# Kernel optimization log

Hardware: AMD Instinct MI355X
Metric: run time of the kernel (lower is better)

The kernel has to match this reference:

```python
"""Hybrid bidirectional encoder trunk (DEPTH layers, one shared residual stream).

Per layer l, with conditioning c (BATCH, D_MODEL):
  (sh1, sc1, g1, sh2, sc2, g2) = silu(c) @ ada_w[l] + ada_b[l]
  h   = RMSNorm(x) * (1 + sc1) + sh1
  P   = h @ w_in[l]  -> [q_latent | kv_latent | k_rope | dilated q,k,v | gate_a | gate_b]
  y_a = MLA(q_latent, kv_latent, k_rope)            (8 heads, bidirectional, rotary)
  y_b = DilatedWindowAttention(dilated q,k,v)       (8 heads, 3 (window, dilation) patterns, T5 bias)
  x   = x + g1 * ( (sigmoid(gate_a) * (y_a @ Wa) + sigmoid(gate_b) * (y_b @ Wb)) @ w_out )
  h   = RMSNorm(x) * (1 + sc2) + sh2
  x   = x + g2 * SwiGLU(h)
Inputs: x (BATCH, SEQ, D_MODEL) f32, c (BATCH, D_MODEL) f32, positions (BATCH, SEQ) int32, weights.
Output: (BATCH, SEQ, D_MODEL).
"""
import math
import jax, jax.numpy as jnp
from jax import lax
import numpy as np

D_MODEL = 1024
BATCH = 16
SEQ = 4096
DEPTH = 4

MLA_HEADS = 8
MLA_Q_LORA = 256
MLA_KV_LORA = 128
MLA_NOPE = 64
MLA_ROPE = 32
MLA_V = 64
MLA_QK = MLA_NOPE + MLA_ROPE
ROPE_THETA = 10000.0
Q_BLOCK = 128
DIL_HEADS = 8
DIL_HEAD_DIM = 64
DIL_PATTERNS = ((128, 1), (512, 4), (2048, 16))
REL_BUCKETS = 32
REL_MAX_DIST = 1024
FFN_HIDDEN = -(-8 * D_MODEL // (3 * 256)) * 256
EPS = 1e-6
NEG_INF = -1e30
IN_SIZES = (MLA_Q_LORA, MLA_KV_LORA, MLA_ROPE, 3 * DIL_HEADS * DIL_HEAD_DIM, D_MODEL, D_MODEL)
IN_COLS = sum(IN_SIZES)
IN_SPLIT = tuple(int(s) for s in np.cumsum(IN_SIZES)[:-1])


def rmsnorm(x, g):
    x32 = x.astype(jnp.float32)
    r = lax.rsqrt(jnp.mean(x32 * x32, axis=-1, keepdims=True) + EPS)
    return (x32 * r).astype(x.dtype) * g


def modulate(h, shift, scale):
    return h * (1.0 + scale[:, None, :]) + shift[:, None, :]


def rope_tables(positions, dtype):
    half = MLA_ROPE // 2
    inv = ROPE_THETA ** (-jnp.arange(half, dtype=jnp.float32) / half)
    ang = positions.astype(jnp.float32)[..., None] * inv
    return jnp.cos(ang)[:, :, None, :].astype(dtype), jnp.sin(ang)[:, :, None, :].astype(dtype)


def apply_rope(x, cos, sin):
    half = x.shape[-1] // 2
    x1, x2 = x[..., :half], x[..., half:]
    return jnp.concatenate([x1 * cos - x2 * sin, x2 * cos + x1 * sin], axis=-1)


def t5_bucket(rel):
    nb = REL_BUCKETS // 2
    max_exact = nb // 2
    ret = jnp.where(rel > 0, nb, 0)
    n = jnp.abs(rel)
    nf = jnp.maximum(n, 1).astype(jnp.float32)
    large = max_exact + (jnp.log(nf / max_exact) / math.log(REL_MAX_DIST / max_exact) * (nb - max_exact)).astype(jnp.int32)
    large = jnp.minimum(large, nb - 1)
    return ret + jnp.where(n < max_exact, n, large)


def mla_attention(q_c, kv_c, k_rope, cos, sin, q_a_norm, w_q_b, kv_a_norm, w_kv_b, q_norm, k_norm):
    B, S, _ = q_c.shape
    q = (rmsnorm(q_c, q_a_norm) @ w_q_b).reshape(B, S, MLA_HEADS, MLA_QK)
    kv = (rmsnorm(kv_c, kv_a_norm) @ w_kv_b).reshape(B, S, MLA_HEADS, MLA_NOPE + MLA_V)
    k_nope, v = kv[..., :MLA_NOPE], kv[..., MLA_NOPE:]
    k = jnp.concatenate([k_nope, jnp.broadcast_to(k_rope[:, :, None, :], (B, S, MLA_HEADS, MLA_ROPE))], axis=-1)
    q = rmsnorm(q, q_norm)
    k = rmsnorm(k, k_norm)
    q = jnp.concatenate([q[..., :MLA_NOPE], apply_rope(q[..., MLA_NOPE:], cos, sin)], axis=-1)
    k = jnp.concatenate([k[..., :MLA_NOPE], apply_rope(k[..., MLA_NOPE:], cos, sin)], axis=-1)
    scale = MLA_QK ** -0.5
    n_blk = S // Q_BLOCK
    qb = q.reshape(B, n_blk, Q_BLOCK, MLA_HEADS, MLA_QK).transpose(1, 0, 2, 3, 4)

    def attend(qi):
        s = jnp.einsum('bqhd,bkhd->bhqk', qi, k).astype(jnp.float32) * scale
        p = jax.nn.softmax(s, axis=-1).astype(v.dtype)
        return jnp.einsum('bhqk,bkhd->bqhd', p, v)

    o = lax.map(attend, qb)
    return o.transpose(1, 0, 2, 3, 4).reshape(B, S, MLA_HEADS * MLA_V)


def strided_band_attention(q, k, v, dil, half, rel_bias):
    '''Query at position s attends to keys s + o*dil, o in [-half, half] (in range).
    Keys are gathered by stride: positions with equal residue mod dil form a subsequence,
    inside which the pattern is a +-half band handled as banded blocks of width half.
    q, k, v: (B, S, H, dh). Returns output (B, S, H, dh) f32 and log-denominator (B, S, H) f32.'''
    B, S, H, dh = q.shape
    L = S // dil
    W = half
    n = -(-L // W)
    Lp = n * W

    def to_sub(t):
        return t.reshape(B, L, dil, H, dh).transpose(0, 2, 3, 1, 4)

    qb = jnp.pad(to_sub(q), ((0, 0), (0, 0), (0, 0), (0, Lp - L), (0, 0))).reshape(B, dil, H, n, W, dh)
    kv_pad = ((0, 0), (0, 0), (0, 0), (W, Lp - L + W), (0, 0))

    def bands(t):
        tb = jnp.pad(to_sub(t), kv_pad).reshape(B, dil, H, n + 2, W, dh)
        return jnp.concatenate([tb[:, :, :, :-2], tb[:, :, :, 1:-1], tb[:, :, :, 2:]], axis=-2)

    kb, vb = bands(k), bands(v)
    s = jnp.einsum('brhnqd,brhnkd->brhnqk', qb, kb).astype(jnp.float32) * (dh ** -0.5)
    qi = jnp.arange(W)[:, None]
    ki = jnp.arange(3 * W)[None, :]
    rel = ki - W - qi
    key_idx = jnp.arange(n)[:, None, None] * W + ki[None] - W
    valid = (jnp.abs(rel) <= W)[None] & (key_idx >= 0) & (key_idx < L)
    bias = rel_bias[t5_bucket(rel * dil)].astype(jnp.float32).transpose(2, 0, 1)
    s = jnp.where(valid, s + bias[:, None], NEG_INF)
    m = jnp.max(s, axis=-1, keepdims=True)
    p = jnp.exp(s - m)
    den = jnp.sum(p, axis=-1)
    o = jnp.einsum('brhnqk,brhnkd->brhnqd', p, vb.astype(jnp.float32)) / den[..., None]
    lse = m[..., 0] + jnp.log(den)
    o = o.reshape(B, dil, H, Lp, dh)[:, :, :, :L].transpose(0, 3, 1, 2, 4).reshape(B, S, H, dh)
    lse = lse.reshape(B, dil, H, Lp)[..., :L].transpose(0, 3, 1, 2).reshape(B, S, H)
    return o, lse


def dilated_attention(qkv, rel_bias, q_norm, k_norm):
    B, S, _ = qkv.shape
    qkv = qkv.reshape(B, S, 3, DIL_HEADS, DIL_HEAD_DIM)
    q = rmsnorm(qkv[:, :, 0], q_norm)
    k = rmsnorm(qkv[:, :, 1], k_norm)
    v = qkv[:, :, 2]
    outs, lses = [], []
    for window, dil in DIL_PATTERNS:
        o, lse = strided_band_attention(q, k, v, dil, window // (2 * dil), rel_bias)
        outs.append(o)
        lses.append(lse)
    w = jax.nn.softmax(jnp.stack(lses, axis=0), axis=0)
    y = jnp.einsum('pbsh,pbshd->bshd', w, jnp.stack(outs, axis=0))
    return y.reshape(B, S, DIL_HEADS * DIL_HEAD_DIM).astype(qkv.dtype)


def swiglu(h, w_gate, w_up, w_down):
    return (jax.nn.silu(h @ w_gate) * (h @ w_up)) @ w_down


def setup_inputs(seed: int = 0) -> dict:
    key = jax.random.key(seed)
    ks = jax.random.split(key, 24)
    f32 = jnp.float32

    def w(k, shape, fan_in):
        return jax.random.normal(k, shape, f32) * (fan_in ** -0.5)

    def gain(k, shape):
        return 1.0 + 0.02 * jax.random.normal(k, shape, f32)

    return {
        'x': jax.random.normal(ks[0], (BATCH, SEQ, D_MODEL), f32),
        'c': jax.random.normal(ks[1], (BATCH, D_MODEL), f32),
        'positions': jax.random.randint(ks[2], (BATCH, 1), 0, 1024, dtype=jnp.int32) + jnp.arange(SEQ, dtype=jnp.int32)[None, :],
        'rel_bias': 0.5 * jax.random.normal(ks[3], (REL_BUCKETS, DIL_HEADS), f32),
        'norm1_g': gain(ks[4], (DEPTH, D_MODEL)),
        'norm2_g': gain(ks[5], (DEPTH, D_MODEL)),
        'ada_w': 0.5 * w(ks[6], (DEPTH, D_MODEL, 6 * D_MODEL), D_MODEL),
        'ada_b': 0.02 * jax.random.normal(ks[7], (DEPTH, 6 * D_MODEL), f32),
        'w_in': w(ks[8], (DEPTH, D_MODEL, IN_COLS), D_MODEL),
        'q_a_norm': gain(ks[9], (DEPTH, MLA_Q_LORA)),
        'w_q_b': w(ks[10], (DEPTH, MLA_Q_LORA, MLA_HEADS * MLA_QK), MLA_Q_LORA),
        'kv_a_norm': gain(ks[11], (DEPTH, MLA_KV_LORA)),
        'w_kv_b': w(ks[12], (DEPTH, MLA_KV_LORA, MLA_HEADS * (MLA_NOPE + MLA_V)), MLA_KV_LORA),
        'q_norm_a': gain(ks[13], (DEPTH, MLA_QK)),
        'k_norm_a': gain(ks[14], (DEPTH, MLA_QK)),
        'q_norm_b': gain(ks[15], (DEPTH, DIL_HEAD_DIM)),
        'k_norm_b': gain(ks[16], (DEPTH, DIL_HEAD_DIM)),
        'w_branch_a': w(ks[17], (DEPTH, MLA_HEADS * MLA_V, D_MODEL), MLA_HEADS * MLA_V),
        'w_branch_b': w(ks[18], (DEPTH, DIL_HEADS * DIL_HEAD_DIM, D_MODEL), DIL_HEADS * DIL_HEAD_DIM),
        'w_out': w(ks[19], (DEPTH, D_MODEL, D_MODEL), D_MODEL),
        'w_ffn_gate': w(ks[20], (DEPTH, D_MODEL, FFN_HIDDEN), D_MODEL),
        'w_ffn_up': w(ks[21], (DEPTH, D_MODEL, FFN_HIDDEN), D_MODEL),
        'w_ffn_down': w(ks[22], (DEPTH, FFN_HIDDEN, D_MODEL), FFN_HIDDEN),
    }


def reference(x, c, positions, rel_bias, norm1_g, norm2_g, ada_w, ada_b, w_in, q_a_norm, w_q_b,
              kv_a_norm, w_kv_b, q_norm_a, k_norm_a, q_norm_b, k_norm_b, w_branch_a, w_branch_b,
              w_out, w_ffn_gate, w_ffn_up, w_ffn_down):
    cos, sin = rope_tables(positions, x.dtype)
    c_act = jax.nn.silu(c)
    for l in range(DEPTH):
        mod = c_act @ ada_w[l] + ada_b[l]
        sh1, sc1, g1, sh2, sc2, g2 = jnp.split(mod, 6, axis=-1)
        h = modulate(rmsnorm(x, norm1_g[l]), sh1, sc1)
        proj = h @ w_in[l]
        q_c, kv_c, k_r, qkv_b, gate_a, gate_b = jnp.split(proj, IN_SPLIT, axis=-1)
        y_a = mla_attention(q_c, kv_c, k_r, cos, sin, q_a_norm[l], w_q_b[l], kv_a_norm[l], w_kv_b[l],
                            q_norm_a[l], k_norm_a[l])
        y_b = dilated_attention(qkv_b, rel_bias, q_norm_b[l], k_norm_b[l])
        merged = jax.nn.sigmoid(gate_a) * (y_a @ w_branch_a[l]) + jax.nn.sigmoid(gate_b) * (y_b @ w_branch_b[l])
        x = x + g1[:, None, :] * (merged @ w_out[l])
        h = modulate(rmsnorm(x, norm2_g[l]), sh2, sc2)
        x = x + g2[:, None, :] * swiglu(h, w_ffn_gate[l], w_ffn_up[l], w_ffn_down[l])
    return x
```

## Files before the change

### kernel.hip

```cpp
#include <hip/hip_runtime.h>
#include <hip/hip_cooperative_groups.h>
#include <cstdio>
#include <cstdint>
namespace cg = cooperative_groups;
__device__ __forceinline__ int otid() { int t = (int)threadIdx.x; asm volatile("" : "+v"(t)); return t; }
__device__ __forceinline__ int obid() { int b = (int)blockIdx.x; asm volatile("" : "+s"(b)); return b; }

#include <cmath>
namespace pg8 {
#define PG8_LAS __attribute__((address_space(3)))
typedef unsigned short bf16_t;
typedef short bf16x8 __attribute__((ext_vector_type(8)));
typedef float f32x4 __attribute__((ext_vector_type(4)));
typedef unsigned u32x4 __attribute__((ext_vector_type(4)));
constexpr int BM = 256, BK = 64, HALF = 128, HTB = HALF * BK * 2  , STAGE_BYTES = 8 * HTB, NXCD = 8, WGM = 8;

__host__ __device__ __forceinline__ int lds_byte(int r, int c) { const int st = (r >> 4) * 2 + (c >> 5), rr = r & 15, cc = c & 31, ob = rr * 64 + cc * 2; return st * 1024 + (ob ^ (((ob >> 9) & 1) << 5)); }
__host__ __device__ __forceinline__ void stage_rc(int b, int& R, int& C) { const int st = b / 1024, sb = b % 1024, swz = sb ^ (((sb >> 9) & 1) << 5); R = (st >> 1) * 16 + swz / 64; C = (st & 1) * 32 + (swz % 64) / 2; }
__host__ __device__ __forceinline__ int perm32(int rho) { const int n = rho >> 4, i = rho & 15; return 8 * (i >> 2) + 4 * n + (i & 3); }

struct Unit { int pm, pn; };
struct Gemm { const bf16_t* A; const bf16_t* Bt; int M, N, K, lda, asplit, aoff2; };

struct StaticOrder {
// ... 4 lines not shown
        int wgid = (int)L; { const int q = nwg / NXCD, r = nwg % NXCD, xcd = wgid % NXCD, off = wgid / NXCD; wgid = (xcd < r ? xcd * (q + 1) : r * (q + 1) + (xcd - r) * q) + off; }
        const int nig = WGM * nN, gid = wgid / nig, fm = gid * WGM, gsz = (nM - fm) < WGM ? (nM - fm) : WGM;
        u.pm = fm + ((wgid % nig) % gsz); u.pn = (wgid % nig) / gsz; return true;
    }
    __device__ __forceinline__ void a_ready(const Unit&) const {}
    __device__ __forceinline__ void done(const Unit&) const {}
};


__device__ __forceinline__ unsigned cvt_pk_bf16(float lo, float hi) { unsigned r; asm volatile("v_cvt_pk_bf16_f32 %0, %1, %2" : "=v"(r) : "v"(lo), "v"(hi)); return r; }
typedef unsigned u32x2 __attribute__((ext_vector_type(2)));
__device__ __forceinline__ float bf_lo(unsigned w) { return __builtin_bit_cast(float, w << 16); }
__device__ __forceinline__ float bf_hi(unsigned w) { return __builtin_bit_cast(float, w & 0xffff0000u); }
__device__ __forceinline__ float sigmoidf_(float x) { return 1.0f / (1.0f + __builtin_amdgcn_exp2f(-1.4426950408889634f * x)); }

constexpr float RMS_EPS = 1e-6f;
constexpr size_t DPLANE = (size_t)65536 * 512;
constexpr float LOG2E = 1.4426950408889634f;
constexpr float QSCALE_B = 0.125f * 1.4426950408889634f;
constexpr float QSCALE_A = 0.10206207261596575f * 1.4426950408889634f;

struct EpiIn {
    static constexpr bool PERM = false, AFTER_DRAIN = false, MIDHOOK = false;
    bf16_t* PA; bf16_t* DIL; bf16_t* GATES; float* ssq_q; float* ssq_kv; const float* qn; const float* kn; const float* ssq1; const float* bw;
    __device__ __forceinline__ void operator()(const f32x4 (&acc_)[2][2][4][2], const Unit& u, int wr, int wc, int fr, int fq) const {
        { const int ln_ = otid() & 63; fr = ln_ & 15; fq = ln_ >> 4; }
        const int pn = u.pn; const size_t rowb = (size_t)u.pm * BM + wr * 64 + fr;
        f32x4 bv[2][2]; float r8[2][4];
        { const float* bwp = bw + (size_t)(u.pm >> 4) * 4096 + pn * BM + wc * 32 + fq * 4;
#pragma unroll
          for (int bj = 0; bj < 2; ++bj)
#pragma unroll
              for (int n = 0; n < 2; ++n) bv[bj][n] = *(const f32x4*)(bwp + bj * HALF + n * 16);
#pragma unroll
          for (int ai = 0; ai < 2; ++ai)
#pragma unroll
              for (int m = 0; m < 4; ++m) r8[ai][m] = __builtin_amdgcn_rsqf(ssq1[rowb + ai * HALF + m * 16] * (1.0f / 1024.0f) + RMS_EPS); }
#define EPIIN_VAL(ai, bj, m, n) (acc_[ai][bj][m][n] * r8[ai][m] + bv[bj][n])
        if (pn < 2) {
            float* sq = pn == 0 ? ssq_q : ssq_kv;
#pragma unroll
            for (int ai = 0; ai < 2; ++ai)
#pragma unroll
                for (int m = 0; m < 4; ++m) { const size_t row = rowb + ai * HALF + m * 16; float s = 0.f;
#pragma unroll
                    for (int bj = 0; bj < 2; ++bj)
#pragma unroll
                        for (int n = 0; n < 2; ++n) { const f32x4 v = EPIIN_VAL(ai, bj, m, n);
                            u32x2 w; w.x = cvt_pk_bf16(v[0], v[1]); w.y = cvt_pk_bf16(v[2], v[3]);
                            *(u32x2*)(PA + row * 512 + pn * 256 + bj * HALF + wc * 32 + n * 16 + fq * 4) = w;
                            if (pn == 0 || bj == 0) s += (v[0] * v[0] + v[1] * v[1]) + (v[2] * v[2] + v[3] * v[3]); }
                    s += __shfl_xor(s, 16); s += __shfl_xor(s, 32);
                    if (fq == 0) atomicAdd(sq + row, s); }
        } else if (pn < 6) {
            const int sec = (pn - 2) >> 1, head = 4 * ((pn - 2) & 1) + wc; const float* gp = sec == 0 ? qn : kn; const float gs = sec == 0 ? QSCALE_B : 1.0f;
            f32x4 gv[2][2];
#pragma unroll
            for (int bj = 0; bj < 2; ++bj)
#pragma unroll
                for (int n = 0; n < 2; ++n) gv[bj][n] = *(const f32x4*)(gp + 32 * bj + 16 * n + 4 * fq) * gs;
#pragma unroll
            for (int ai = 0; ai < 2; ++ai)
#pragma unroll
                for (int m = 0; m < 4; ++m) { const size_t row = rowb + ai * HALF + m * 16; float s = 0.f;
#pragma unroll
                    for (int bj = 0; bj < 2; ++bj)
#pragma unroll
                        for (int n = 0; n < 2; ++n) { const f32x4 v = EPIIN_VAL(ai, bj, m, n); s += (v[0] * v[0] + v[1] * v[1]) + (v[2] * v[2] + v[3] * v[3]); }
                    s += __shfl_xor(s, 16); s += __shfl_xor(s, 32);
                    const float r = __builtin_amdgcn_rsqf(s * (1.0f / 64.0f) + RMS_EPS);
#pragma unroll
                    for (int bj = 0; bj < 2; ++bj)
#pragma unroll
                        for (int n = 0; n < 2; ++n) { const f32x4 v = EPIIN_VAL(ai, bj, m, n) * r * gv[bj][n];
                            u32x2 w; w.x = cvt_pk_bf16(v[0], v[1]); w.y = cvt_pk_bf16(v[2], v[3]);
                            *(u32x2*)(DIL + (size_t)sec * DPLANE + ((((row >> 12) * 8 + head) << 12) + (row & 4095)) * 64 + 32 * bj + 16 * n + 4 * fq) = w; } }
// ... 5 lines not shown
#pragma unroll
                    for (int bj = 0; bj < 2; ++bj)
#pragma unroll
                        for (int n = 0; n < 2; ++n) { const f32x4 v = EPIIN_VAL(ai, bj, m, n);
                            u32x2 w; w.x = cvt_pk_bf16(v[0], v[1]); w.y = cvt_pk_bf16(v[2], v[3]);
                            *(u32x2*)(DIL + 2 * DPLANE + ((((row >> 12) * 8 + (pn - 6) * 4 + 2 * bj + (wc >> 1)) << 12) + (row & 4095)) * 64 + 32 * (wc & 1) + n * 16 + fq * 4) = w; } }
        } else {
#pragma unroll
            for (int ai = 0; ai < 2; ++ai)
#pragma unroll
                for (int m = 0; m < 4; ++m) { const size_t row = rowb + ai * HALF + m * 16;
#pragma unroll
                    for (int bj = 0; bj < 2; ++bj)
#pragma unroll
                        for (int n = 0; n < 2; ++n) { const f32x4 v = EPIIN_VAL(ai, bj, m, n);
                            u32x2 w; w.x = cvt_pk_bf16(sigmoidf_(v[0]), sigmoidf_(v[1])); w.y = cvt_pk_bf16(sigmoidf_(v[2]), sigmoidf_(v[3]));
                            *(u32x2*)(GATES + row * 2048 + (pn - 8) * 256 + bj * HALF + wc * 32 + n * 16 + fq * 4) = w; } }
        }
    }
};
#undef EPIIN_VAL
struct EpiRowScale2 {
    static constexpr bool PERM = true, AFTER_DRAIN = false, MIDHOOK = false;
    bf16_t* Oq; bf16_t* Okv; const float* ssq_q; const float* ssq_kv;
    __device__ __forceinline__ void operator()(const f32x4 (&acc)[2][2][4][2], const Unit& u, int wr, int wc, int fr, int fq) const {
        { const int ln_ = otid() & 63; fr = ln_ & 15; fq = ln_ >> 4; }
        const bool isq = u.pn < 3; const int pnl = isq ? u.pn : u.pn - 3; const int ldc = isq ? 768 : 1024; bf16_t* O = isq ? Oq : Okv; const float* ssq = isq ? ssq_q : ssq_kv; const float invk = isq ? 1.0f / 256.0f : 1.0f / 128.0f;
        const size_t rowb = (size_t)u.pm * BM + wr * 64 + fr; const int col0 = pnl * BM + wc * 32 + 8 * fq;
#pragma unroll
        for (int ai = 0; ai < 2; ++ai)
#pragma unroll
            for (int m = 0; m < 4; ++m) { const size_t row = rowb + ai * HALF + m * 16; const float r = __builtin_amdgcn_rsqf(ssq[row] * invk + RMS_EPS);
#pragma unroll
                for (int bj = 0; bj < 2; ++bj) { const f32x4 v0 = acc[ai][bj][m][0] * r, v1 = acc[ai][bj][m][1] * r;
                    u32x4 w; w.x = cvt_pk_bf16(v0[0], v0[1]); w.y = cvt_pk_bf16(v0[2], v0[3]); w.z = cvt_pk_bf16(v1[0], v1[1]); w.w = cvt_pk_bf16(v1[2], v1[3]);
                    *(u32x4*)(O + row * ldc + col0 + bj * HALF) = w; } }
    }
};
struct EpiRowScale {
    static constexpr bool PERM = true, AFTER_DRAIN = false, MIDHOOK = false;
    bf16_t* O; int ldc; const float* ssq; float invk;
    __device__ __forceinline__ void operator()(const f32x4 (&acc)[2][2][4][2], const Unit& u, int wr, int wc, int fr, int fq) const {
        { const int ln_ = otid() & 63; fr = ln_ & 15; fq = ln_ >> 4; }
        const size_t rowb = (size_t)u.pm * BM + wr * 64 + fr; const int col0 = u.pn * BM + wc * 32 + 8 * fq;
#pragma unroll
        for (int ai = 0; ai < 2; ++ai)
#pragma unroll
            for (int m = 0; m < 4; ++m) { const size_t row = rowb + ai * HALF + m * 16; const float r = __builtin_amdgcn_rsqf(ssq[row] * invk + RMS_EPS);
#pragma unroll
                for (int bj = 0; bj < 2; ++bj) { const f32x4 v0 = acc[ai][bj][m][0] * r, v1 = acc[ai][bj][m][1] * r;
                    u32x4 w; w.x = cvt_pk_bf16(v0[0], v0[1]); w.y = cvt_pk_bf16(v0[2], v0[3]); w.z = cvt_pk_bf16(v1[0], v1[1]); w.w = cvt_pk_bf16(v1[2], v1[3]);
                    *(u32x4*)(O + row * ldc + col0 + bj * HALF) = w; } }
    }
};
struct EpiGate2 {
    static constexpr bool PERM = true, AFTER_DRAIN = false, MIDHOOK = true;
    bf16_t* O; const bf16_t* SIG;
    __device__ __forceinline__ void mid(f32x4 (&acc)[2][2][4][2], const Unit& u, int wr, int wc) const {
        const int ln_ = otid() & 63, fr = ln_ & 15, fq = ln_ >> 4;
// ... 196 lines not shown
}
}

constexpr int NB = 16, SEQ = 4096, DM = 1024, DEPTH = 4, NTOK = NB * SEQ, NH = 8, FFH = 2816, NIN = 4096, INC = 4000;
constexpr int NWAVES = 8, NTHR = 512;
constexpr int LDS_BYTES = 147456, RING_BYTES = 131072;
constexpr size_t MiB = 1u << 20;
constexpr size_t WS_H = 0;
constexpr size_t WS_PA = 128 * MiB;
constexpr size_t WS_DIL = 192 * MiB;
constexpr size_t WS_GATES = 384 * MiB;
constexpr size_t WS_HID = 128 * MiB;
constexpr size_t WS_KVRAW = 640 * MiB;
constexpr size_t WS_K = 768 * MiB;
constexpr size_t WS_V = 864 * MiB;
constexpr size_t WS_W = 928 * MiB, WS_WSTRIDE = 30 * MiB;
constexpr size_t W_IN = 0, W_Q = W_IN + (size_t)NIN * 1024 * 2, W_KV = W_Q + 768 * 256 * 2, W_A = W_KV + 1024 * 256 * 2, W_B = W_A + 1024 * 512 * 2,
                 W_O = W_B + 1024 * 512 * 2, W_1 = W_O + 1024 * 1024 * 2, W_2 = W_1 + (size_t)5632 * 1024 * 2, W_END = W_2 + (size_t)1024 * 2816 * 2;
constexpr size_t WS_MOD = 988 * MiB;
constexpr size_t WS_ROPE = 990 * MiB;
constexpr size_t WS_SSQ = 998 * MiB;
constexpr size_t WS_LSE = 999 * MiB;
constexpr size_t WS_BT = 1001 * MiB;
constexpr size_t WS_BW1 = 1002 * MiB;
constexpr size_t WS_BW2 = 1003 * MiB;
constexpr size_t WS_CTL = 1005 * MiB, CTL_BYTES = 65536;
constexpr size_t WS_END = 1006 * MiB;
static_assert(W_END <= WS_WSTRIDE && WS_W + 2 * WS_WSTRIDE <= WS_MOD, "weights fit");
static_assert(WS_HID + (size_t)NTOK * FFH * 2 <= WS_KVRAW, "hid overlay");

#define LAS __attribute__((address_space(3)))
typedef unsigned short bf16_t;
typedef short bf16x8 __attribute__((ext_vector_type(8)));
typedef short s16x4 __attribute__((ext_vector_type(4)));
typedef float f32x4 __attribute__((ext_vector_type(4)));
typedef float f32x16 __attribute__((ext_vector_type(16)));
typedef unsigned u32x4 __attribute__((ext_vector_type(4)));
typedef unsigned u32x2 __attribute__((ext_vector_type(2)));
using pg8::cvt_pk_bf16; using pg8::bf_lo; using pg8::bf_hi;

struct Params {
    const float *x, *c; const int* pos; const float *rel_bias, *norm1_g, *norm2_g, *ada_w, *ada_b, *w_in, *q_a_norm, *w_q_b, *kv_a_norm, *w_kv_b, *q_norm_a, *k_norm_a, *q_norm_b, *k_norm_b,
        *w_branch_a, *w_branch_b, *w_out, *w_ffn_gate, *w_ffn_up, *w_ffn_down;
    float* out; unsigned char* ws;
    float inv_freq[16];
    int ph_lo, ph_hi;
};

__device__ __forceinline__ float wave_sum(float v) {
#pragma unroll
    for (int o = 1; o < 64; o <<= 1) v += __shfl_xor(v, o);
// ... 50 lines not shown
#pragma unroll
    for (int j = 0; j < 4; ++j) { const int n = (lane >> 3) + 8 * j; const LAS float* s = scr + (8 * c) * 33 + n;
        u32x4 o; o.x = cvt_pk_bf16(s[0 * 33], s[1 * 33]); o.y = cvt_pk_bf16(s[2 * 33], s[3 * 33]); o.z = cvt_pk_bf16(s[4 * 33], s[5 * 33]); o.w = cvt_pk_bf16(s[6 * 33], s[7 * 33]);
        *(u32x4*)(WT + (size_t)(R0 + n) * Kdst + k0 + 8 * c) = o; }
    LDS_WAIT();
}
__device__ __forceinline__ int win_src_col(int R0) {
    const int pn = R0 >> 8, rho = R0 & 255;
    if (pn == 0) return rho;
    if (pn == 1) return rho < 160 ? 256 + rho : -1;
    if (pn < 6) { const int wc = (rho >> 5) & 3, dd = 32 * (rho >> 7); const int sec = (pn - 2) >> 1, head = 4 * ((pn - 2) & 1) + wc; return 416 + sec * 512 + head * 64 + dd; }
    if (pn < 8) return 416 + 1024 + (R0 - 1536);
    return 1952 + (R0 - 2048);
}
__device__ __forceinline__ void conv_weights(const Params& P, int l, unsigned char* wb, LAS unsigned char* lds, int G) {
    const int tid = otid(), lane = tid & 63, wid = __builtin_amdgcn_readfirstlane(tid >> 6);
    LAS float* scr = (LAS float*)(lds + wid * 16384);
    constexpr int I_IN = 16 * 128, I_Q = 4 * 24, I_KV = 4 * 32, I_A = 8 * 32, I_B = 8 * 32, I_O = 16 * 32, I_1 = 16 * 176, I_2 = 44 * 32;
    constexpr int NIT = I_IN + I_Q + I_KV + I_A + I_B + I_O + I_1 + I_2;
    for (int it = obid() * NWAVES + wid; it < NIT; it += G * NWAVES) {
        int r = it;
        if (r < I_IN) { const int kb = r / 128, rb = r % 128; tr_item(P.w_in + (size_t)l * 1024 * INC, INC, kb * 64, win_src_col(rb * 32), nullptr, (bf16_t*)(wb + W_IN), 1024, rb * 32, scr, lane); continue; } r -= I_IN;
        if (r < I_Q) { const int kb = r / 24, rb = r % 24; tr_item(P.w_q_b + (size_t)l * 256 * 768, 768, kb * 64, rb * 32, P.q_a_norm + l * 256, (bf16_t*)(wb + W_Q), 256, rb * 32, scr, lane); continue; } r -= I_Q;
        if (r < I_KV) { const int kb = r / 32, rb = r % 32; tr_item(P.w_kv_b + (size_t)l * 128 * 1024, 1024, kb * 64, kb < 2 ? rb * 32 : -1, P.kv_a_norm + l * 128, (bf16_t*)(wb + W_KV), 256, rb * 32, scr, lane); continue; } r -= I_KV;
        if (r < I_A) { const int kb = r / 32, rb = r % 32; tr_item(P.w_branch_a + (size_t)l * 512 * 1024, 1024, kb * 64, rb * 32, nullptr, (bf16_t*)(wb + W_A), 1024, rb * 32, scr, lane); continue; } r -= I_A;
        if (r < I_B) { const int kb = r / 32, rb = r % 32; tr_item(P.w_branch_b + (size_t)l * 512 * 1024, 1024, kb * 64, rb * 32, nullptr, (bf16_t*)(wb + W_A) + 512, 1024, rb * 32, scr, lane); continue; } r -= I_B;
        if (r < I_O) { const int kb = r / 32, rb = r % 32; tr_item(P.w_out + (size_t)l * 1024 * 1024, 1024, kb * 64, rb * 32, nullptr, (bf16_t*)(wb + W_O), 1024, rb * 32, scr, lane); continue; } r -= I_O;
        if (r < I_1) { const int kb = r / 176, rb = r % 176; const int R0 = rb * 32, pn = R0 >> 8, rho = R0 & 255;
            const float* src = (rho < 128 ? P.w_ffn_gate : P.w_ffn_up) + (size_t)l * 1024 * FFH;
            tr_item(src, FFH, kb * 64, pn * 128 + (rho & 127), nullptr, (bf16_t*)(wb + W_1), 1024, R0, scr, lane); continue; } r -= I_1;
        { const int kb = r / 32, rb = r % 32; tr_item(P.w_ffn_down + (size_t)l * FFH * 1024, 1024, kb * 64, rb * 32, nullptr, (bf16_t*)(wb + W_2), FFH, rb * 32, scr, lane); }
    }
}

__device__ __forceinline__ void norm_phase(const float* xin, const float* g, const float* mod  , int sh_off, int sc_off, bf16_t* H, int G) {
    const int tid = otid(), lane = tid & 63, wid = __builtin_amdgcn_readfirstlane(tid >> 6);
    for (int m = obid() * NWAVES + wid; m < NTOK; m += G * NWAVES) {
        const f32x4* xr = (const f32x4*)(xin + (size_t)m * DM) + lane; f32x4 v[4]; float s = 0.f;
#pragma unroll
        for (int j = 0; j < 4; ++j) { v[j] = xr[64 * j]; s += (v[j][0] * v[j][0] + v[j][1] * v[j][1]) + (v[j][2] * v[j][2] + v[j][3] * v[j][3]); }
        const float r = __builtin_amdgcn_rsqf(wave_sum(s) * (1.0f / DM) + pg8::RMS_EPS);
        const float* mb = mod + (size_t)(m >> 12) * 6144;
#pragma unroll
        for (int j = 0; j < 4; ++j) { const int col = 4 * lane + 256 * j;
            const f32x4 gv = *(const f32x4*)(g + col), sc = *(const f32x4*)(mb + sc_off + col), sh = *(const f32x4*)(mb + sh_off + col);
            const f32x4 o = (v[j] * r) * gv * (1.0f + sc) + sh;
            u32x2 w; w.x = cvt_pk_bf16(o[0], o[1]); w.y = cvt_pk_bf16(o[2], o[3]);
// ... 55 lines not shown
    for (int c = 0; c < 8; ++c) s += ssq8(*(const u32x4*)(src_nope + 8 * c));
#pragma unroll
    for (int c = 0; c < 4; ++c) s += ssq8(*(const u32x4*)(src_rope + 8 * c));
    const float r = __builtin_amdgcn_rsqf(s * (1.0f / 96.0f) + pg8::RMS_EPS);
    asm volatile("" ::: "memory");
#pragma unroll
    for (int c = 0; c < 8; ++c) { float f[8]; unpack8(*(const u32x4*)(src_nope + 8 * c), f);
#pragma unroll
        for (int i = 0; i < 8; ++i) f[i] = f[i] * r * gain[8 * c + i] * oscale;
        *(u32x4*)(dst + 8 * c) = pack8(f); asm volatile("" ::: "memory"); }
    float x[32];
#pragma unroll
    for (int c = 0; c < 4; ++c) unpack8(*(const u32x4*)(src_rope + 8 * c), x + 8 * c);
#pragma unroll
    for (int i = 0; i < 32; ++i) x[i] = x[i] * r * gain[64 + i];
#pragma unroll
    for (int i = 0; i < 16; ++i) { const float cs = rope[i], sn = rope[16 + i]; const float x1 = x[i], x2 = x[16 + i]; x[i] = (x1 * cs - x2 * sn) * oscale; x[16 + i] = (x2 * cs + x1 * sn) * oscale; }
#pragma unroll
    for (int c = 0; c < 4; ++c) *(u32x4*)(dst + 64 + 8 * c) = pack8(x + 8 * c);
    asm volatile("" ::: "memory");
}
__device__ __forceinline__ void prep_phase(const Params& P, int l, int G) {
    const bf16_t* KVRAW = (const bf16_t*)(P.ws + WS_KVRAW); const bf16_t* PA = (const bf16_t*)(P.ws + WS_PA);
    bf16_t* K = (bf16_t*)(P.ws + WS_K); bf16_t* V = (bf16_t*)(P.ws + WS_V); const float* ROPE = (const float*)(P.ws + WS_ROPE);
    const float* kg = P.k_norm_a + l * 96;
    for (int idx = obid() * NTHR + otid(); idx < NTOK * NH; idx += G * NTHR) { const int t = idx >> 3, h = idx & 7;
        const float* rp = ROPE + (size_t)t * 32;
        const bf16_t* kp = KVRAW + (size_t)t * 1024 + h * 128;
        const size_t hrow = ((size_t)((t >> 12) * 8 + h) << 12) + (t & 4095);
        head_norm_rope(kp, PA + (size_t)t * 512 + 384, K + hrow * 96, kg, rp, 1.0f);
        bf16_t* vo = V + hrow * 64;
#pragma unroll
        for (int c = 0; c < 8; ++c) *(u32x4*)(vo + 8 * c) = *(const u32x4*)(kp + 64 + 8 * c);
    }
}
typedef short v4i16_t __attribute__((ext_vector_type(4)));
__device__ __forceinline__ s16x4 vtr(const LAS unsigned char* p) { return __builtin_bit_cast(s16x4, __builtin_amdgcn_ds_read_tr16_b64_v4i16((LAS v4i16_t*)p)); }
__device__ __forceinline__ bf16x8 cat8(s16x4 a, s16x4 b) { return (bf16x8){a[0], a[1], a[2], a[3], b[0], b[1], b[2], b[3]}; }
__device__ __forceinline__ bf16x8 packp(const f32x16& p, int o) {
    u32x4 w; w.x = cvt_pk_bf16(p[o + 0], p[o + 1]); w.y = cvt_pk_bf16(p[o + 2], p[o + 3]); w.z = cvt_pk_bf16(p[o + 4], p[o + 5]); w.w = cvt_pk_bf16(p[o + 6], p[o + 7]);
    return __builtin_bit_cast(bf16x8, w);
}
__device__ __forceinline__ float max16(const f32x16& p) {
    float a = fmaxf(fmaxf(p[0], p[1]), fmaxf(p[2], p[3])), b = fmaxf(fmaxf(p[4], p[5]), fmaxf(p[6], p[7]));
    float c = fmaxf(fmaxf(p[8], p[9]), fmaxf(p[10], p[11])), d = fmaxf(fmaxf(p[12], p[13]), fmaxf(p[14], p[15]));
    return fmaxf(fmaxf(a, b), fmaxf(c, d));
}
#define MFMA32(a, b, c) __builtin_amdgcn_mfma_f32_32x32x16_bf16((a), (b), (c), 0, 0, 0)
constexpr int KP = 208, VP = 192;
constexpr int KT_B = 64 * KP, VT_B = 64 * VP;
constexpr int MLA_K0 = 0, MLA_V0 = 2 * KT_B;

constexpr float MLA_THR = 8.0f;
__device__ __forceinline__ float max3f(float a, float b, float c) { float r; asm("v_max3_f32 %0, %1, %2, %3" : "=v"(r) : "v"(a), "v"(b), "v"(c)); return r; }
__device__ __forceinline__ float rowmax32(const f32x16& a, const f32x16& b) {
    float x = max3f(a[0], a[1], a[2]), y = max3f(b[0], b[1], b[2]);
// ... 258 lines not shown
        unsigned nloc = b.st[0], nx = b.st[1];
        if (nloc == 0u) { xcd_barrier_complete(bar, b.x, nloc, nx); b.st[0] = nloc; b.st[1] = nx; }
        const unsigned old = xb_add(&bar[XB_XSUB(b.x)], 1u);
        const unsigned gen = old / nloc;
        if (old + 1u == (gen + 1u) * nloc) {
            __builtin_amdgcn_fence(__ATOMIC_RELEASE, "agent");
            asm volatile("s_waitcnt vmcnt(0)" ::: "memory");
            const unsigned og = xb_add(&bar[XB_TOP], 1u);
            const unsigned tg = og / nx;
            if (og + 1u == (tg + 1u) * nx) xb_add(&bar[XB_TOPGEN], 1u);
            else XB_SPIN(xb_ld(&bar[XB_TOPGEN]) == tg, bar);
            __builtin_amdgcn_fence(__ATOMIC_ACQUIRE, "agent");
            xb_add(&bar[XB_XGEN(b.x)], 1u);
            asm volatile("s_waitcnt vmcnt(0)" ::: "memory");
        } else {
            XB_SPIN(xb_ld(&bar[XB_XGEN(b.x)]) == gen, bar);
            __builtin_amdgcn_fence(__ATOMIC_ACQUIRE, "agent");
            asm volatile("s_waitcnt vmcnt(0)" ::: "memory");
        }
    }
    __syncthreads();
}

constexpr int NPHASE = 2 + DEPTH * 8;
__device__ __forceinline__ unsigned char* opaque_ptr(unsigned char* p) { asm volatile("" : "+s"(p)); return p; }
#define GEMM(EpiT, Ev, Ap, Bp, Nn, Kk, Ld) do { pg8::Gemm g_{(Ap), (Bp), NTOK, (Nn), (Kk), (Ld), 1 << 30, 0}; pg8::StaticOrder S_; S_.init(NTOK, (Nn), G, obid()); \
        pg8::gemm_phase<EpiT, pg8::StaticOrder, true, true>(lds, g_, S_, (Ev)); } while (0)
#define BF(off) ((bf16_t*)(ws + (off)))
#define FP(off) ((float*)(ws + (off)))
#define WB(l_, off) ((bf16_t*)(ws + WS_W + (size_t)((l_) & 1) * WS_WSTRIDE + (off)))
__global__ void __launch_bounds__(NTHR, 2) mega_fwd(Params P0) {
    extern __shared__ __attribute__((aligned(16))) unsigned char lds_raw[];
    LAS unsigned char* lds = (LAS unsigned char*)lds_raw;
    cg::grid_group grid = cg::this_grid();
    { volatile LAS unsigned* misc = (volatile LAS unsigned*)(lds + RING_BYTES + 320); if (otid() < 32) misc[otid()] = 0u; }
    __syncthreads();
    XcdBarrier xbar = xcd_barrier_post((unsigned*)(P0.ws + WS_CTL) + 1024, (volatile LAS unsigned*)(lds + RING_BYTES + 320) + 8);
    { volatile LAS unsigned* misc = (volatile LAS unsigned*)(lds + RING_BYTES + 320);
      if (otid() == 0) { const unsigned x = xb_xcc_id(); misc[16] = xb_add((unsigned*)(P0.ws + WS_CTL) + 8192 + 64 * x, 1u); misc[17] = x; } }
    __syncthreads();
    const int ph_lo = P0.ph_lo, ph_hi = P0.ph_hi;
    for (int ph = ph_lo; ph < ph_hi; ++ph) {
        int G_ = (int)gridDim.x; asm volatile("" : "+s"(G_)); const int G = G_;
        typedef const __attribute__((address_space(4))) Params* kparams_t;
        kparams_t kp_ = (kparams_t)__builtin_amdgcn_kernarg_segment_ptr(); asm volatile("" : "+s"(kp_));
        const Params& P = *(const Params*)kp_;
        unsigned char* ws = opaque_ptr(P.ws);
        const int l = ph > 1 ? (ph - 2) / 8 : 0, k = ph > 1 ? (ph - 2) % 8 + 2 : ph;
        const size_t modl = (size_t)l * 16 * 6144;
        switch (k) {
        case 0: {
            phase0(P, lds, G);
            float* SSQ = FP(WS_SSQ);
            for (int i = obid() * NTHR + otid(); i < 2 * NTOK; i += G * NTHR) SSQ[i] = 0.f;
            __syncthreads();
            conv_weights(P, 0, ws + WS_W, lds, G);
        } break;
        case 1: {
            bias_phase(P, lds, G);
            prepass_phase(P.x, P.norm1_g, FP(WS_MOD), 1024, BF(WS_H), FP(WS_SSQ) + 2 * NTOK, G);
        } break;
        case 2: {
            pg8::EpiIn E{BF(WS_PA), BF(WS_DIL), BF(WS_GATES), FP(WS_SSQ), FP(WS_SSQ) + NTOK, P.q_norm_b + l * 64, P.k_norm_b + l * 64, FP(WS_SSQ) + 2 * NTOK, FP(WS_BW1) + (size_t)l * 16 * 4096};
            GEMM(pg8::EpiIn, E, BF(WS_H), WB(l, W_IN), NIN, 1024, 1024);
        } break;
        case 3: {
            pg8::EpiRowScale2 E{BF(WS_H), BF(WS_KVRAW), FP(WS_SSQ), FP(WS_SSQ) + NTOK};
            { pg8::Gemm g_{BF(WS_PA), WB(l, W_Q), NTOK, 1792, 256, 512, 3, 256}; pg8::StaticOrder S_; S_.init(NTOK, 1792, G, obid()); pg8::gemm_phase<pg8::EpiRowScale2, pg8::StaticOrder, true, true>(lds, g_, S_, E); }
        } break;
        case 4: prep_phase(P, l, G); break;
        case 5: {
            { float* SSQ = FP(WS_SSQ); for (int i = obid() * NTHR + otid(); i < 4 * NTOK; i += G * NTHR) SSQ[i] = 0.f; }
            if (l + 1 < DEPTH) { conv_weights(P, l + 1, ws + WS_W + (size_t)((l + 1) & 1) * WS_WSTRIDE, lds, G); __syncthreads(); }
            bf16_t* Y = BF(WS_KVRAW);
            if (G == 256) { int xcd = obid() & 7, slot = obid() >> 3;
                { const unsigned* tk = (const unsigned*)(ws + WS_CTL) + 8192; bool even = true;
#pragma unroll
                  for (int x = 0; x < 8; ++x) even = even && (__hip_atomic_load(tk + 64 * x, __ATOMIC_RELAXED, __HIP_MEMORY_SCOPE_AGENT) == 32u);
                  if (even) { volatile LAS unsigned* misc = (volatile LAS unsigned*)(lds + RING_BYTES + 320); slot = (int)misc[16]; xcd = (int)misc[17]; } }
                slot = __builtin_amdgcn_readfirstlane(slot); xcd = __builtin_amdgcn_readfirstlane(xcd);
                for (int i = 0; i < 8; ++i) { const int bh = ((i * 2 + (slot >> 4)) << 3) + xcd; mla_unit(lds, BF(WS_H), BF(WS_K), BF(WS_V), Y, P.q_norm_a + l * 96, FP(WS_ROPE), bh >> 3, bh & 7, slot & 15); }
            } else { for (int u = obid(); u < NB * NH * 16; u += G) mla_unit(lds, BF(WS_H), BF(WS_K), BF(WS_V), Y, P.q_norm_a + l * 96, FP(WS_ROPE), u >> 7, (u >> 4) & 7, u & 15); }
            __syncthreads();
            for (int u = obid(); u < NB * NH * 4; u += G) dil_unit(lds, BF(WS_DIL), Y, BF(WS_PA), FP(WS_LSE), FP(WS_BT), u >> 5, (u >> 2) & 7, u & 3);
        } break;
        case 6: {
            pg8::EpiGate2 E{BF(WS_H), BF(WS_GATES)}; GEMM(pg8::EpiGate2, E, BF(WS_KVRAW), WB(l, W_A), 1024, 1024, 1024);
        } break;
        case 7: {
            pg8::EpiResid E{l == 0 ? P.x : P.out, P.out, FP(WS_MOD) + modl + 2048, BF(WS_KVRAW), P.norm2_g + l * DM, FP(WS_MOD) + modl + 4096, FP(WS_SSQ) + 3 * NTOK};
            GEMM(pg8::EpiResid, E, BF(WS_H), WB(l, W_O), 1024, 1024, 1024);
        } break;
        case 8: {
            pg8::EpiSwiGLU E{BF(WS_HID), FP(WS_SSQ) + 3 * NTOK, FP(WS_BW2) + (size_t)l * 16 * 5632}; GEMM(pg8::EpiSwiGLU, E, BF(WS_KVRAW), WB(l, W_1), 5632, 1024, 1024);
        } break;
// ... 38 lines not shown
```

Measured before the change: 14.99 ms.

## Fuse MLA key head-norm, rope and V split into kv_b GEMM epilogue

The kv_b projection epilogue now writes K and V directly in per-head layout. It applies the per-head RMSNorm, using a k_rope sum of squares accumulated in the w_in epilogue, and applies rotary to the rope part. This removes the separate prep_phase pass and one grid-wide phase barrier per layer, along with the KVRAW round trip through memory. The kv_b weight columns are permuted during weight conversion so each wave tile maps to a head's nope or V slice. The cost is a heavier epilogue and extra atomics on a new sum-of-squares buffer.

```diff
diff --git a/kernel.hip b/kernel.hip
--- a/kernel.hip
+++ b/kernel.hip
@@ -50,7 +50,7 @@
 
 struct EpiIn {
     static constexpr bool PERM = false, AFTER_DRAIN = false, MIDHOOK = false;
-    bf16_t* PA; bf16_t* DIL; bf16_t* GATES; float* ssq_q; float* ssq_kv; const float* qn; const float* kn; const float* ssq1; const float* bw;
+    bf16_t* PA; bf16_t* DIL; bf16_t* GATES; float* ssq_q; float* ssq_kv; float* ssq_kr; const float* qn; const float* kn; const float* ssq1; const float* bw;
     __device__ __forceinline__ void operator()(const f32x4 (&acc_)[2][2][4][2], const Unit& u, int wr, int wc, int fr, int fq) const {
         { const int ln_ = otid() & 63; fr = ln_ & 15; fq = ln_ >> 4; }
         const int pn = u.pn; const size_t rowb = (size_t)u.pm * BM + wr * 64 + fr;
@@ -70,16 +70,18 @@
 #pragma unroll
             for (int ai = 0; ai < 2; ++ai)
 #pragma unroll
-                for (int m = 0; m < 4; ++m) { const size_t row = rowb + ai * HALF + m * 16; float s = 0.f;
+                for (int m = 0; m < 4; ++m) { const size_t row = rowb + ai * HALF + m * 16; float s = 0.f, s2 = 0.f;
 #pragma unroll
                     for (int bj = 0; bj < 2; ++bj)
 #pragma unroll
                         for (int n = 0; n < 2; ++n) { const f32x4 v = EPIIN_VAL(ai, bj, m, n);
                             u32x2 w; w.x = cvt_pk_bf16(v[0], v[1]); w.y = cvt_pk_bf16(v[2], v[3]);
                             *(u32x2*)(PA + row * 512 + pn * 256 + bj * HALF + wc * 32 + n * 16 + fq * 4) = w;
-                            if (pn == 0 || bj == 0) s += (v[0] * v[0] + v[1] * v[1]) + (v[2] * v[2] + v[3] * v[3]); }
+                            const float q = (v[0] * v[0] + v[1] * v[1]) + (v[2] * v[2] + v[3] * v[3]);
+                            if (pn == 0 || bj == 0) s += q; else s2 += q; }
                     s += __shfl_xor(s, 16); s += __shfl_xor(s, 32);
-                    if (fq == 0) atomicAdd(sq + row, s); }
+                    if (fq == 0) atomicAdd(sq + row, s);
+                    if (pn == 1 && wc == 0) { s2 += __shfl_xor(s2, 16); s2 += __shfl_xor(s2, 32); if (fq == 0) atomicAdd(ssq_kr + row, s2); } }
         } else if (pn < 6) {
             const int sec = (pn - 2) >> 1, head = 4 * ((pn - 2) & 1) + wc; const float* gp = sec == 0 ? qn : kn; const float gs = sec == 0 ? QSCALE_B : 1.0f;
             f32x4 gv[2][2];
@@ -131,19 +133,64 @@
 #undef EPIIN_VAL
 struct EpiRowScale2 {
     static constexpr bool PERM = true, AFTER_DRAIN = false, MIDHOOK = false;
-    bf16_t* Oq; bf16_t* Okv; const float* ssq_q; const float* ssq_kv;
+    unsigned char* ws; const float* kg;
+    static constexpr size_t O_Q = 0, O_PA = 128u << 20, O_K = 768u << 20, O_V = 864u << 20, O_ROPE = 990u << 20, O_SSQ = 998u << 20, O_SSQKR = (1001u << 20) + 65536;
     __device__ __forceinline__ void operator()(const f32x4 (&acc)[2][2][4][2], const Unit& u, int wr, int wc, int fr, int fq) const {
         { const int ln_ = otid() & 63; fr = ln_ & 15; fq = ln_ >> 4; }
-        const bool isq = u.pn < 3; const int pnl = isq ? u.pn : u.pn - 3; const int ldc = isq ? 768 : 1024; bf16_t* O = isq ? Oq : Okv; const float* ssq = isq ? ssq_q : ssq_kv; const float invk = isq ? 1.0f / 256.0f : 1.0f / 128.0f;
-        const size_t rowb = (size_t)u.pm * BM + wr * 64 + fr; const int col0 = pnl * BM + wc * 32 + 8 * fq;
-#pragma unroll
-        for (int ai = 0; ai < 2; ++ai)
-#pragma unroll
-            for (int m = 0; m < 4; ++m) { const size_t row = rowb + ai * HALF + m * 16; const float r = __builtin_amdgcn_rsqf(ssq[row] * invk + RMS_EPS);
-#pragma unroll
-                for (int bj = 0; bj < 2; ++bj) { const f32x4 v0 = acc[ai][bj][m][0] * r, v1 = acc[ai][bj][m][1] * r;
-                    u32x4 w; w.x = cvt_pk_bf16(v0[0], v0[1]); w.y = cvt_pk_bf16(v0[2], v0[3]); w.z = cvt_pk_bf16(v1[0], v1[1]); w.w = cvt_pk_bf16(v1[2], v1[3]);
-                    *(u32x4*)(O + row * ldc + col0 + bj * HALF) = w; } }
+        bf16_t* Oq = (bf16_t*)(ws + O_Q); bf16_t* Kp = (bf16_t*)(ws + O_K); bf16_t* Vp = (bf16_t*)(ws + O_V); const bf16_t* PA = (const bf16_t*)(ws + O_PA); const float* ROPE = (const float*)(ws + O_ROPE);
+        const float* ssq_q = (const float*)(ws + O_SSQ); const float* ssq_kv = ssq_q + 65536; const float* ssq_kr = (const float*)(ws + O_SSQKR);
+        const size_t rowb = (size_t)u.pm * BM + wr * 64 + fr;
+        if (u.pn < 3) {
+            const int col0 = u.pn * BM + wc * 32 + 8 * fq;
+#pragma unroll
+            for (int ai = 0; ai < 2; ++ai)
+#pragma unroll
+                for (int m = 0; m < 4; ++m) { const size_t row = rowb + ai * HALF + m * 16; const float r = __builtin_amdgcn_rsqf(ssq_q[row] * (1.0f / 256.0f) + RMS_EPS);
+#pragma unroll
+                    for (int bj = 0; bj < 2; ++bj) { const f32x4 v0 = acc[ai][bj][m][0] * r, v1 = acc[ai][bj][m][1] * r;
+                        u32x4 w; w.x = cvt_pk_bf16(v0[0], v0[1]); w.y = cvt_pk_bf16(v0[2], v0[3]); w.z = cvt_pk_bf16(v1[0], v1[1]); w.w = cvt_pk_bf16(v1[2], v1[3]);
+                        *(u32x4*)(Oq + row * 768 + col0 + bj * HALF) = w; } }
+        } else {
+            const int head = (u.pn - 3) * 2 + (wc & 1); float rh8[2][4];
+#pragma unroll
+            for (int ai = 0; ai < 2; ++ai)
+#pragma unroll
+                for (int m = 0; m < 4; ++m) { const size_t row = rowb + ai * HALF + m * 16; const float r = __builtin_amdgcn_rsqf(ssq_kv[row] * (1.0f / 128.0f) + RMS_EPS);
+                    const size_t hrow = ((((row >> 12) * 8 + head) << 12) + (row & 4095));
+                    if (wc >= 2) {
+#pragma unroll
+                        for (int bj = 0; bj < 2; ++bj) { const f32x4 a = acc[ai][bj][m][0] * r, b = acc[ai][bj][m][1] * r;
+                            u32x4 w; w.x = cvt_pk_bf16(a[0], a[1]); w.y = cvt_pk_bf16(a[2], a[3]); w.z = cvt_pk_bf16(b[0], b[1]); w.w = cvt_pk_bf16(b[2], b[3]);
+                            *(u32x4*)(Vp + hrow * 64 + 32 * bj + 8 * fq) = w; }
+                    } else {
+                        float s = 0.f;
+#pragma unroll
+                        for (int bj = 0; bj < 2; ++bj) { const f32x4 a = acc[ai][bj][m][0], b = acc[ai][bj][m][1]; s += ((a[0] * a[0] + a[1] * a[1]) + (a[2] * a[2] + a[3] * a[3])) + ((b[0] * b[0] + b[1] * b[1]) + (b[2] * b[2] + b[3] * b[3])); }
+                        s += __shfl_xor(s, 16); s += __shfl_xor(s, 32);
+                        const float rh = __builtin_amdgcn_rsqf((s * r * r + ssq_kr[row]) * (1.0f / 96.0f) + RMS_EPS); const float rr = r * rh;
+#pragma unroll
+                        for (int bj = 0; bj < 2; ++bj) { const f32x4 a = acc[ai][bj][m][0] * rr * *(const f32x4*)(kg + 32 * bj + 8 * fq), b = acc[ai][bj][m][1] * rr * *(const f32x4*)(kg + 32 * bj + 8 * fq + 4);
+                            u32x4 w; w.x = cvt_pk_bf16(a[0], a[1]); w.y = cvt_pk_bf16(a[2], a[3]); w.z = cvt_pk_bf16(b[0], b[1]); w.w = cvt_pk_bf16(b[2], b[3]);
+                            *(u32x4*)(Kp + hrow * 96 + 32 * bj + 8 * fq) = w; }
+                        rh8[ai][m] = rh;
+                    }
+                    asm volatile("" ::: "memory"); }
+            if (wc < 2) {
+#pragma unroll
+                for (int ai = 0; ai < 2; ++ai)
+#pragma unroll
+                    for (int m = 0; m < 4; ++m) { const size_t row = rowb + ai * HALF + m * 16; const size_t hrow = ((((row >> 12) * 8 + head) << 12) + (row & 4095)); const float rh = rh8[ai][m];
+                        const bf16_t* krp = PA + row * 512 + 384; const float* rp = ROPE + row * 32;
+#pragma unroll
+                        for (int e = 0; e < 2; ++e) { const int i0 = 4 * fq + 2 * e;
+                            const unsigned xa = *(const unsigned*)(krp + i0), xb = *(const unsigned*)(krp + 16 + i0);
+                            const float c0 = rp[i0], c1 = rp[i0 + 1], s0 = rp[16 + i0], s1 = rp[16 + i0 + 1];
+                            const float a0 = bf_lo(xa) * rh * kg[64 + i0], a1 = bf_hi(xa) * rh * kg[64 + i0 + 1], b0 = bf_lo(xb) * rh * kg[80 + i0], b1 = bf_hi(xb) * rh * kg[80 + i0 + 1];
+                            *(unsigned*)(Kp + hrow * 96 + 64 + i0) = cvt_pk_bf16(a0 * c0 - b0 * s0, a1 * c1 - b1 * s1);
+                            *(unsigned*)(Kp + hrow * 96 + 80 + i0) = cvt_pk_bf16(b0 * c0 + a0 * s0, b1 * c1 + a1 * s1); }
+                        asm volatile("" ::: "memory"); }
+            }
+        }
     }
 };
 struct EpiRowScale {
@@ -386,11 +433,13 @@
 constexpr size_t WS_SSQ = 998 * MiB;
 constexpr size_t WS_LSE = 999 * MiB;
 constexpr size_t WS_BT = 1001 * MiB;
+constexpr size_t WS_SSQKR = 1001 * MiB + 65536;
 constexpr size_t WS_BW1 = 1002 * MiB;
 constexpr size_t WS_BW2 = 1003 * MiB;
 constexpr size_t WS_CTL = 1005 * MiB, CTL_BYTES = 65536;
 constexpr size_t WS_END = 1006 * MiB;
 static_assert(W_END <= WS_WSTRIDE && WS_W + 2 * WS_WSTRIDE <= WS_MOD, "weights fit");
+static_assert(pg8::EpiRowScale2::O_Q == WS_H && pg8::EpiRowScale2::O_PA == WS_PA && pg8::EpiRowScale2::O_K == WS_K && pg8::EpiRowScale2::O_V == WS_V && pg8::EpiRowScale2::O_ROPE == WS_ROPE && pg8::EpiRowScale2::O_SSQ == WS_SSQ && pg8::EpiRowScale2::O_SSQKR == WS_SSQKR, "EpiRowScale2 offsets");
 static_assert(WS_HID + (size_t)NTOK * FFH * 2 <= WS_KVRAW, "hid overlay");
 
 #define LAS __attribute__((address_space(3)))
@@ -487,7 +536,9 @@
         int r = it;
         if (r < I_IN) { const int kb = r / 128, rb = r % 128; tr_item(P.w_in + (size_t)l * 1024 * INC, INC, kb * 64, win_src_col(rb * 32), nullptr, (bf16_t*)(wb + W_IN), 1024, rb * 32, scr, lane); continue; } r -= I_IN;
         if (r < I_Q) { const int kb = r / 24, rb = r % 24; tr_item(P.w_q_b + (size_t)l * 256 * 768, 768, kb * 64, rb * 32, P.q_a_norm + l * 256, (bf16_t*)(wb + W_Q), 256, rb * 32, scr, lane); continue; } r -= I_Q;
-        if (r < I_KV) { const int kb = r / 32, rb = r % 32; tr_item(P.w_kv_b + (size_t)l * 128 * 1024, 1024, kb * 64, kb < 2 ? rb * 32 : -1, P.kv_a_norm + l * 128, (bf16_t*)(wb + W_KV), 256, rb * 32, scr, lane); continue; } r -= I_KV;
+        if (r < I_KV) { const int kb = r / 32, rb = r % 32; const int R0 = rb * 32, pnl = R0 >> 8, rho = R0 & 255, wcq = (rho >> 5) & 3;
+            const int jsrc = (pnl * 2 + (wcq & 1)) * 128 + (wcq >= 2 ? 64 : 0) + 32 * (rho >> 7);
+            tr_item(P.w_kv_b + (size_t)l * 128 * 1024, 1024, kb * 64, kb < 2 ? jsrc : -1, P.kv_a_norm + l * 128, (bf16_t*)(wb + W_KV), 256, R0, scr, lane); continue; } r -= I_KV;
         if (r < I_A) { const int kb = r / 32, rb = r % 32; tr_item(P.w_branch_a + (size_t)l * 512 * 1024, 1024, kb * 64, rb * 32, nullptr, (bf16_t*)(wb + W_A), 1024, rb * 32, scr, lane); continue; } r -= I_A;
         if (r < I_B) { const int kb = r / 32, rb = r % 32; tr_item(P.w_branch_b + (size_t)l * 512 * 1024, 1024, kb * 64, rb * 32, nullptr, (bf16_t*)(wb + W_A) + 512, 1024, rb * 32, scr, lane); continue; } r -= I_B;
         if (r < I_O) { const int kb = r / 32, rb = r % 32; tr_item(P.w_out + (size_t)l * 1024 * 1024, 1024, kb * 64, rb * 32, nullptr, (bf16_t*)(wb + W_O), 1024, rb * 32, scr, lane); continue; } r -= I_O;
@@ -589,16 +640,13 @@
 }
 __device__ __forceinline__ void prep_phase(const Params& P, int l, int G) {
     const bf16_t* KVRAW = (const bf16_t*)(P.ws + WS_KVRAW); const bf16_t* PA = (const bf16_t*)(P.ws + WS_PA);
-    bf16_t* K = (bf16_t*)(P.ws + WS_K); bf16_t* V = (bf16_t*)(P.ws + WS_V); const float* ROPE = (const float*)(P.ws + WS_ROPE);
+    bf16_t* K = (bf16_t*)(P.ws + WS_K); const float* ROPE = (const float*)(P.ws + WS_ROPE);
     const float* kg = P.k_norm_a + l * 96;
     for (int idx = obid() * NTHR + otid(); idx < NTOK * NH; idx += G * NTHR) { const int t = idx >> 3, h = idx & 7;
         const float* rp = ROPE + (size_t)t * 32;
         const bf16_t* kp = KVRAW + (size_t)t * 1024 + h * 128;
         const size_t hrow = ((size_t)((t >> 12) * 8 + h) << 12) + (t & 4095);
         head_norm_rope(kp, PA + (size_t)t * 512 + 384, K + hrow * 96, kg, rp, 1.0f);
-        bf16_t* vo = V + hrow * 64;
-#pragma unroll
-        for (int c = 0; c < 8; ++c) *(u32x4*)(vo + 8 * c) = *(const u32x4*)(kp + 64 + 8 * c);
     }
 }
 typedef short v4i16_t __attribute__((ext_vector_type(4)));
@@ -903,7 +951,7 @@
     __syncthreads();
 }
 
-constexpr int NPHASE = 2 + DEPTH * 8;
+constexpr int NPHASE = 2 + DEPTH * 7;
 __device__ __forceinline__ unsigned char* opaque_ptr(unsigned char* p) { asm volatile("" : "+s"(p)); return p; }
 #define GEMM(EpiT, Ev, Ap, Bp, Nn, Kk, Ld) do { pg8::Gemm g_{(Ap), (Bp), NTOK, (Nn), (Kk), (Ld), 1 << 30, 0}; pg8::StaticOrder S_; S_.init(NTOK, (Nn), G, obid()); \
         pg8::gemm_phase<EpiT, pg8::StaticOrder, true, true>(lds, g_, S_, (Ev)); } while (0)
@@ -927,13 +975,14 @@
         kparams_t kp_ = (kparams_t)__builtin_amdgcn_kernarg_segment_ptr(); asm volatile("" : "+s"(kp_));
         const Params& P = *(const Params*)kp_;
         unsigned char* ws = opaque_ptr(P.ws);
-        const int l = ph > 1 ? (ph - 2) / 8 : 0, k = ph > 1 ? (ph - 2) % 8 + 2 : ph;
+        const int l = ph > 1 ? (ph - 2) / 7 : 0, kk_ = ph > 1 ? (ph - 2) % 7 + 2 : ph; const int k = kk_ >= 4 ? kk_ + 1 : kk_;
         const size_t modl = (size_t)l * 16 * 6144;
         switch (k) {
         case 0: {
             phase0(P, lds, G);
             float* SSQ = FP(WS_SSQ);
-            for (int i = obid() * NTHR + otid(); i < 2 * NTOK; i += G * NTHR) SSQ[i] = 0.f;
+            float* SKR = FP(WS_SSQKR);
+            for (int i = obid() * NTHR + otid(); i < 2 * NTOK; i += G * NTHR) { SSQ[i] = 0.f; if (i < NTOK) SKR[i] = 0.f; }
             __syncthreads();
             conv_weights(P, 0, ws + WS_W, lds, G);
         } break;
@@ -942,16 +991,15 @@
             prepass_phase(P.x, P.norm1_g, FP(WS_MOD), 1024, BF(WS_H), FP(WS_SSQ) + 2 * NTOK, G);
         } break;
         case 2: {
-            pg8::EpiIn E{BF(WS_PA), BF(WS_DIL), BF(WS_GATES), FP(WS_SSQ), FP(WS_SSQ) + NTOK, P.q_norm_b + l * 64, P.k_norm_b + l * 64, FP(WS_SSQ) + 2 * NTOK, FP(WS_BW1) + (size_t)l * 16 * 4096};
+            pg8::EpiIn E{BF(WS_PA), BF(WS_DIL), BF(WS_GATES), FP(WS_SSQ), FP(WS_SSQ) + NTOK, FP(WS_SSQKR), P.q_norm_b + l * 64, P.k_norm_b + l * 64, FP(WS_SSQ) + 2 * NTOK, FP(WS_BW1) + (size_t)l * 16 * 4096};
             GEMM(pg8::EpiIn, E, BF(WS_H), WB(l, W_IN), NIN, 1024, 1024);
         } break;
         case 3: {
-            pg8::EpiRowScale2 E{BF(WS_H), BF(WS_KVRAW), FP(WS_SSQ), FP(WS_SSQ) + NTOK};
+            pg8::EpiRowScale2 E{ws, P.k_norm_a + l * 96};
             { pg8::Gemm g_{BF(WS_PA), WB(l, W_Q), NTOK, 1792, 256, 512, 3, 256}; pg8::StaticOrder S_; S_.init(NTOK, 1792, G, obid()); pg8::gemm_phase<pg8::EpiRowScale2, pg8::StaticOrder, true, true>(lds, g_, S_, E); }
         } break;
-        case 4: prep_phase(P, l, G); break;
         case 5: {
-            { float* SSQ = FP(WS_SSQ); for (int i = obid() * NTHR + otid(); i < 4 * NTOK; i += G * NTHR) SSQ[i] = 0.f; }
+            { float* SSQ = FP(WS_SSQ); float* SKR = FP(WS_SSQKR); for (int i = obid() * NTHR + otid(); i < 4 * NTOK; i += G * NTHR) { SSQ[i] = 0.f; if (i < NTOK) SKR[i] = 0.f; } }
             if (l + 1 < DEPTH) { conv_weights(P, l + 1, ws + WS_W + (size_t)((l + 1) & 1) * WS_WSTRIDE, lds, G); __syncthreads(); }
             bf16_t* Y = BF(WS_KVRAW);
             if (G == 256) { int xcd = obid() & 7, slot = obid() >> 3;
```

New measurement: 14.68 ms. 2.1% less time.
